# Kernel tuning notes

Hardware: AMD Instinct MI355X
Metric: run time of the kernel (lower is better)

Reference implementation:

```python
"""Two layers of a hybrid diffusion / flow-matching backbone over latent tokens.

Each layer: adaLN-modulated RMSNorm -> one combined input projection whose columns feed
(A) a bidirectional RG-LRU branch (centred depthwise conv, forward + backward real-gated
linear recurrences with separate gate/decay parameters, GeLU gate branch) and
(B) a multi-scale PoolFormer branch (four channel groups, centred windows 2/4/8/16,
mean minus token, per-group linear map, per-channel scale), plus two per-channel sigmoid
branch gates. Each branch is projected to D_MODEL, gated, summed, then one output projection.
Then an adaLN-modulated squared-ReLU MLP. Context tokens pass through the same weights,
modulated by c_ctx, and see only context; latent recurrences start from the final context
state of their direction. One final RMSNorm on the latent stream.

Inputs: x (B, SEQ, D), c (B, D), ctx (B, CTX_LEN, D), c_ctx (D,), per-layer parameters
stacked on a leading DEPTH axis. Output: (B, SEQ, D).
"""
import jax, jax.numpy as jnp
from jax import lax

D_MODEL = 1024
BATCH = 4
SEQ = 4096
DEPTH = 2

GRID_W = 64
CTX_LEN = 256
D_LRU = 1024
LRU_HEADS = 16
LRU_HEAD_DIM = D_LRU // LRU_HEADS
CONV_WIDTH = 4
CONV_PAD = (2, 1)
LRU_C = 8.0
D_POOL = 512
POOL_WINDOWS = (2, 4, 8, 16)
POOL_GROUP = D_POOL // len(POOL_WINDOWS)
D_FF = 4 * D_MODEL
N_BRANCH = 2
D_IN = 2 * D_LRU + D_POOL + N_BRANCH * D_MODEL
IN_SPLITS = (D_LRU, 2 * D_LRU, 2 * D_LRU + D_POOL)
N_MOD = 6
EPS = 1e-6


def rms_norm(x, g):
    xf = x.astype(jnp.float32)
    y = xf * lax.rsqrt(jnp.mean(xf * xf, axis=-1, keepdims=True) + EPS)
    return (y * g.astype(jnp.float32)).astype(x.dtype)


def modulate(x, g, shift, scale):
    return rms_norm(x, g) * (1.0 + scale[:, None, :]) + shift[:, None, :]


def depthwise_conv(u, w, b):
    y = lax.conv_general_dilated(
        u, w[:, None, :].astype(u.dtype), window_strides=(1,), padding=[CONV_PAD],
        dimension_numbers=('NWC', 'WIO', 'NWC'), feature_group_count=u.shape[-1])
    return y + b


def rglru_coeffs(uc, w_r, b_r, w_i, b_i, lam):
    bsz, L, _ = uc.shape
    uh = uc.reshape(bsz, L, LRU_HEADS, LRU_HEAD_DIM)
    r = jax.nn.sigmoid(jnp.einsum('blhd,hde->blhe', uh, w_r).reshape(bsz, L, D_LRU) + b_r)
    i = jax.nn.sigmoid(jnp.einsum('blhd,hde->blhe', uh, w_i).reshape(bsz, L, D_LRU) + b_i)
    log_a = -LRU_C * r.astype(jnp.float32) * jax.nn.softplus(-lam.astype(jnp.float32))
    a = jnp.exp(log_a)
    b = jnp.sqrt(-jnp.expm1(2.0 * log_a)) * (i * uc).astype(jnp.float32)
    return a, b


def linear_scan(a, b, h0, reverse):
    if reverse:
        a, b = jnp.flip(a, axis=1), jnp.flip(b, axis=1)
    b = b.at[:, 0].add(a[:, 0] * h0)

    def combine(e1, e2):
        a1, b1 = e1
        a2, b2 = e2
        return a1 * a2, a2 * b1 + b2

    _, h = lax.associative_scan(combine, (a, b), axis=1)
    if reverse:
        h = jnp.flip(h, axis=1)
    return h


def rglru_bidirectional(u_lat, u_ctx, conv_w, conv_b, w_r, b_r, w_i, b_i, lam):
    uc_l = depthwise_conv(u_lat, conv_w, conv_b)
    uc_c = depthwise_conv(u_ctx, conv_w, conv_b)
    h0 = jnp.zeros((u_ctx.shape[0], D_LRU), jnp.float32)
    out_l = jnp.zeros(uc_l.shape, jnp.float32)
    out_c = jnp.zeros(uc_c.shape, jnp.float32)
    for d, rev in enumerate((False, True)):
        a_c, b_c = rglru_coeffs(uc_c, w_r[d], b_r[d], w_i[d], b_i[d], lam[d])
        h_c = linear_scan(a_c, b_c, h0, rev)
        h_final = h_c[:, 0] if rev else h_c[:, -1]
        a_l, b_l = rglru_coeffs(uc_l, w_r[d], b_r[d], w_i[d], b_i[d], lam[d])
        out_l = out_l + linear_scan(a_l, b_l, h_final, rev)
        out_c = out_c + h_c
    return out_l.astype(u_lat.dtype), out_c.astype(u_ctx.dtype)


def pool_mixer(p, pool_w, pool_scale):
    L = p.shape[-2]
    pf = p.astype(jnp.float32)
    cs = jnp.concatenate([jnp.zeros_like(pf[..., :1, :]), jnp.cumsum(pf, axis=-2)], axis=-2)
    t = jnp.arange(L)
    groups = []
    for gi, w in enumerate(POOL_WINDOWS):
        sl = slice(gi * POOL_GROUP, (gi + 1) * POOL_GROUP)
        lo = jnp.clip(t - w // 2, 0, L)
        hi = jnp.clip(t + w - w // 2, 0, L)
        csg = cs[..., sl]
        mean = (jnp.take(csg, hi, axis=-2) - jnp.take(csg, lo, axis=-2)) / (hi - lo).astype(jnp.float32)[:, None]
        groups.append(mean - pf[..., sl])
    m = jnp.stack(groups, axis=-2)
    y = jnp.einsum('bnlgc,gce->bnlge', m.astype(p.dtype), pool_w)
    return y.reshape(p.shape) * pool_scale


def branch_merge(h_lru, g, p_mixed, gt, w_lru_out, w_pool_out, w_o):
    lru_out = (h_lru * jax.nn.gelu(g)) @ w_lru_out
    pool_out = p_mixed @ w_pool_out
    g_lru, g_pool = jnp.split(jax.nn.sigmoid(gt), N_BRANCH, axis=-1)
    return (g_lru * lru_out + g_pool * pool_out) @ w_o


def sq_relu_mlp(h, w1, w2):
    return jnp.square(jax.nn.relu(h @ w1)) @ w2


def setup_inputs(seed: int = 0) -> dict:
    key = jax.random.key(seed)
    ks = jax.random.split(key, 24)
    f32 = jnp.float32
    D, L_ = D_MODEL, DEPTH

    def nrm(k, shape, scale):
        return jax.random.normal(k, shape, f32) * scale

    u = jax.random.uniform(ks[15], (L_, 2, D_LRU), f32, minval=0.9, maxval=0.999)
    return {
        "x": nrm(ks[0], (BATCH, SEQ, D), 1.0),
        "c": nrm(ks[1], (BATCH, D), 1.0),
        "ctx": nrm(ks[2], (BATCH, CTX_LEN, D), 1.0),
        "c_ctx": nrm(ks[3], (D,), 1.0),
        "w_ada": nrm(ks[4], (L_, D, N_MOD * D), 0.5 * D ** -0.5),
        "b_ada": nrm(ks[5], (L_, N_MOD * D), 0.02),
        "norm1_g": 1.0 + nrm(ks[6], (L_, D), 0.05),
        "norm2_g": 1.0 + nrm(ks[7], (L_, D), 0.05),
        "w_in": nrm(ks[8], (L_, D, D_IN), D ** -0.5),
        "conv_w": nrm(ks[9], (L_, CONV_WIDTH, D_LRU), CONV_WIDTH ** -0.5),
        "conv_b": nrm(ks[10], (L_, D_LRU), 0.02),
        "lru_w_r": nrm(ks[11], (L_, 2, LRU_HEADS, LRU_HEAD_DIM, LRU_HEAD_DIM), LRU_HEAD_DIM ** -0.5),
        "lru_b_r": nrm(ks[12], (L_, 2, D_LRU), 0.02),
        "lru_w_i": nrm(ks[13], (L_, 2, LRU_HEADS, LRU_HEAD_DIM, LRU_HEAD_DIM), LRU_HEAD_DIM ** -0.5),
        "lru_b_i": nrm(ks[14], (L_, 2, D_LRU), 0.02),
        "lru_lambda": jnp.log(u) - jnp.log1p(-u),
        "w_lru_out": nrm(ks[16], (L_, D_LRU, D), D_LRU ** -0.5),
        "pool_w": nrm(ks[17], (L_, len(POOL_WINDOWS), POOL_GROUP, POOL_GROUP), POOL_GROUP ** -0.5),
        "pool_scale": 1.0 + nrm(ks[18], (L_, D_POOL), 0.1),
        "w_pool_out": nrm(ks[19], (L_, D_POOL, D), D_POOL ** -0.5),
        "w_o": nrm(ks[20], (L_, D, D), D ** -0.5),
        "mlp_w1": nrm(ks[21], (L_, D, D_FF), D ** -0.5),
        "mlp_w2": nrm(ks[22], (L_, D_FF, D), D_FF ** -0.5),
        "final_g": 1.0 + nrm(ks[23], (D,), 0.05),
    }


def reference(x, c, ctx, c_ctx, w_ada, b_ada, norm1_g, norm2_g, w_in, conv_w, conv_b,
              lru_w_r, lru_b_r, lru_w_i, lru_b_i, lru_lambda, w_lru_out, pool_w, pool_scale,
              w_pool_out, w_o, mlp_w1, mlp_w2, final_g):
    bsz, seq, _ = x.shape
    rows = seq // GRID_W
    silu_c = jax.nn.silu(c)
    silu_cc = jax.nn.silu(c_ctx)[None]
    for l in range(DEPTH):
        last = l == DEPTH - 1
        shift1, scale1, gate1, shift2, scale2, gate2 = jnp.split(silu_c @ w_ada[l] + b_ada[l], N_MOD, axis=-1)
        cshift1, cscale1, cgate1, cshift2, cscale2, cgate2 = jnp.split(silu_cc @ w_ada[l] + b_ada[l], N_MOD, axis=-1)

        h_l = modulate(x, norm1_g[l], shift1, scale1)
        h_c = modulate(ctx, norm1_g[l], cshift1, cscale1)
        u_l, g_l, p_l, gt_l = jnp.split(h_l @ w_in[l], IN_SPLITS, axis=-1)
        if last:
            u_c = h_c @ w_in[l][:, :D_LRU]
        else:
            u_c, g_c, p_c, gt_c = jnp.split(h_c @ w_in[l], IN_SPLITS, axis=-1)
        hl_lru, hc_lru = rglru_bidirectional(u_l, u_c, conv_w[l], conv_b[l], lru_w_r[l], lru_b_r[l],
                                             lru_w_i[l], lru_b_i[l], lru_lambda[l])
        pm_l = pool_mixer(p_l.reshape(bsz, rows, GRID_W, D_POOL), pool_w[l], pool_scale[l]).reshape(bsz, seq, D_POOL)
        y_l = branch_merge(hl_lru, g_l, pm_l, gt_l, w_lru_out[l], w_pool_out[l], w_o[l])
        x = x + gate1[:, None, :] * y_l
        x = x + gate2[:, None, :] * sq_relu_mlp(modulate(x, norm2_g[l], shift2, scale2), mlp_w1[l], mlp_w2[l])

        if not last:
            pm_c = pool_mixer(p_c[:, None], pool_w[l], pool_scale[l])[:, 0]
            y_c = branch_merge(hc_lru, g_c, pm_c, gt_c, w_lru_out[l], w_pool_out[l], w_o[l])
            ctx = ctx + cgate1[:, None, :] * y_c
            ctx = ctx + cgate2[:, None, :] * sq_relu_mlp(modulate(ctx, norm2_g[l], cshift2, cscale2), mlp_w1[l], mlp_w2[l])
    return rms_norm(x, final_g)
```

## Files before the change

kernel.hip:

```cpp
#include <hip/hip_runtime.h>
#include <hip/hip_cooperative_groups.h>
#include <cstdio>
#include <cstdint>
namespace cg = cooperative_groups;
#ifndef MK_PER_PHASE
#define MK_PER_PHASE 0
#endif
__device__ __forceinline__ int opaque_tid() { int t = threadIdx.x; asm volatile("" : "+v"(t) : : "memory"); return t; }
namespace pg8 {
#define PG8_LAS __attribute__((address_space(3)))
typedef unsigned short bf16_t;
typedef short bf16x8 __attribute__((ext_vector_type(8)));
typedef float f32x4 __attribute__((ext_vector_type(4)));
typedef unsigned u32x4 __attribute__((ext_vector_type(4)));
constexpr int BM = 256, BK = 64, HALF = 128, HTB = HALF * BK * 2  , STAGE_BYTES = 8 * HTB, NXCD = 8, WGM = 8;

__host__ __device__ __forceinline__ int lds_byte(int r, int c) { const int st = (r >> 4) * 2 + (c >> 5), rr = r & 15, cc = c & 31, ob = rr * 64 + cc * 2; return st * 1024 + (ob ^ (((ob >> 9) & 1) << 5)); }
__host__ __device__ __forceinline__ void stage_rc(int b, int& R, int& C) { const int st = b / 1024, sb = b % 1024, swz = sb ^ (((sb >> 9) & 1) << 5); R = (st >> 1) * 16 + swz / 64; C = (st & 1) * 32 + (swz % 64) / 2; }
__host__ __device__ __forceinline__ int perm32(int rho) { const int n = rho >> 4, i = rho & 15; return 8 * (i >> 2) + 4 * n + (i & 3); }

struct Unit { int pm, pn, kb, ks; };
struct Gemm { const bf16_t* A; const bf16_t* Bt; int M, N, K, ld; };

struct StaticOrder {
// ... 7 lines not shown
    }
    __device__ __forceinline__ void a_ready(const Unit&) const {}
    __device__ __forceinline__ void done(const Unit&) const {}
};
struct SplitOrder {
    int nN, nS, ksl, ntot, G, c;
    __host__ __device__ void init(int M, int N, int Kfull, int ksl_, int G_, int c_) { nN = N / BM; nS = Kfull / ksl_; ksl = ksl_; ntot = (M / BM) * nN * nS; G = G_; c = c_; }
    __host__ __device__ bool next(int i, Unit& u) const { const int j = i * G + c; if (j >= ntot) return false; const int ks = j % nS, t = j / nS; u.pn = t % nN; u.pm = t / nN; u.kb = ks * ksl; u.ks = ks; return true; }
    __device__ __forceinline__ void a_ready(const Unit&) const {}
    __device__ __forceinline__ void done(const Unit&) const {}
};
__device__ __forceinline__ unsigned cvt_pk_bf16(float lo, float hi) { unsigned r; asm volatile("v_cvt_pk_bf16_f32 %0, %1, %2" : "=v"(r) : "v"(lo), "v"(hi)); return r; }
__device__ __forceinline__ float bf_lo(unsigned w) { return __uint_as_float(w << 16); }
__device__ __forceinline__ float bf_hi(unsigned w) { return __uint_as_float(w & 0xffff0000u); }
__device__ __forceinline__ float sigm(float x) { return __builtin_amdgcn_rcpf(1.0f + __expf(-x)); }

struct EpiSplit {
    static constexpr bool PERM = true, AFTER_DRAIN = false;
    bf16_t *U, *G, *P, *GT;
    __device__ __forceinline__ void operator()(const f32x4 (&acc)[2][2][4][2], const Unit& u, int wr, int wc, int fr, int fq) const {
        bf16_t* base; int ldc, colt;
        if (u.pn < 4) { base = U; ldc = 1024; colt = u.pn * 256; }
        else if (u.pn < 8) { base = G; ldc = 1024; colt = (u.pn - 4) * 256; }
        else if (u.pn < 10) { base = P; ldc = 512; colt = (u.pn - 8) * 256; }
        else { base = GT; ldc = 2048; colt = (u.pn - 10) * 256; }
        const int row0 = u.pm * BM + wr * 64 + fr, col0 = colt + wc * 32 + 8 * fq;
#pragma unroll
        for (int ai = 0; ai < 2; ++ai)
#pragma unroll
            for (int m = 0; m < 4; ++m) { bf16_t* rowp = base + (size_t)(row0 + ai * HALF + m * 16) * ldc + col0;
#pragma unroll
                for (int bj = 0; bj < 2; ++bj) { const f32x4 v0 = acc[ai][bj][m][0], v1 = acc[ai][bj][m][1];
                    u32x4 w; w.x = cvt_pk_bf16(v0[0], v0[1]); w.y = cvt_pk_bf16(v0[2], v0[3]); w.z = cvt_pk_bf16(v1[0], v1[1]); w.w = cvt_pk_bf16(v1[2], v1[3]);
                    *(u32x4*)(rowp + bj * HALF) = w; } }
    }
};
template <int MODE> struct EpiGate {
    static constexpr bool PERM = true, AFTER_DRAIN = false;
    bf16_t* Z; const bf16_t* GT;
    __device__ __forceinline__ void operator()(const f32x4 (&acc)[2][2][4][2], const Unit& u, int wr, int wc, int fr, int fq) const {
        const int row0 = u.pm * BM + wr * 64 + fr, col0 = u.pn * BM + wc * 32 + 8 * fq;
#pragma unroll
        for (int ai = 0; ai < 2; ++ai)
#pragma unroll
            for (int m = 0; m < 4; ++m) { const size_t row = (size_t)(row0 + ai * HALF + m * 16);
#pragma unroll
                for (int bj = 0; bj < 2; ++bj) { const int col = col0 + bj * HALF;
                    const u32x4 gt = *(const u32x4*)(GT + row * 2048 + (MODE == 0 ? 1024 : 0) + col);
                    f32x4 v0 = acc[ai][bj][m][0], v1 = acc[ai][bj][m][1];
                    v0[0] *= sigm(bf_lo(gt.x)); v0[1] *= sigm(bf_hi(gt.x)); v0[2] *= sigm(bf_lo(gt.y)); v0[3] *= sigm(bf_hi(gt.y));
                    v1[0] *= sigm(bf_lo(gt.z)); v1[1] *= sigm(bf_hi(gt.z)); v1[2] *= sigm(bf_lo(gt.w)); v1[3] *= sigm(bf_hi(gt.w));
                    u32x4* zp = (u32x4*)(Z + row * 1024 + col);
                    if (MODE == 1) { const u32x4 z = *zp;
                        v0[0] += bf_lo(z.x); v0[1] += bf_hi(z.x); v0[2] += bf_lo(z.y); v0[3] += bf_hi(z.y);
                        v1[0] += bf_lo(z.z); v1[1] += bf_hi(z.z); v1[2] += bf_lo(z.w); v1[3] += bf_hi(z.w); }
                    u32x4 w; w.x = cvt_pk_bf16(v0[0], v0[1]); w.y = cvt_pk_bf16(v0[2], v0[3]); w.z = cvt_pk_bf16(v1[0], v1[1]); w.w = cvt_pk_bf16(v1[2], v1[3]);
                    *zp = w; }
                asm volatile("" ::: "memory"); }
    }
};
struct EpiRes {
    static constexpr bool PERM = false, AFTER_DRAIN = false;
    const float* srcL; const float* srcC; float* dstL; float* dstC; const float* gate;
    __device__ __forceinline__ void operator()(const f32x4 (&acc)[2][2][4][2], const Unit& u, int wr, int wc, int fr, int fq) const {
        const bool lat = u.pm < 64;
        const size_t tb = (size_t)(lat ? u.pm : u.pm - 64) * 256 * 1024;
        const float* src = (lat ? srcL : srcC) + tb; float* dst = (lat ? dstL : dstC) + tb;
        const float* gv = gate + (lat ? (u.pm >> 4) : 4) * 6144;
        const int rl0 = wr * 64 + fr, col0 = u.pn * BM + wc * 32 + 4 * fq;
        f32x4 g[2][2];
#pragma unroll
        for (int bj = 0; bj < 2; ++bj)
#pragma unroll
            for (int n = 0; n < 2; ++n) g[bj][n] = *(const f32x4*)(gv + col0 + bj * HALF + n * 16);
#pragma unroll
        for (int ai = 0; ai < 2; ++ai)
#pragma unroll
            for (int m = 0; m < 4; ++m) { const size_t off = (size_t)(rl0 + ai * HALF + m * 16) * 1024 + col0;
#pragma unroll
                for (int bj = 0; bj < 2; ++bj)
#pragma unroll
                    for (int n = 0; n < 2; ++n) { const f32x4 s = *(const f32x4*)(src + off + bj * HALF + n * 16);
                        *(f32x4*)(dst + off + bj * HALF + n * 16) = s + g[bj][n] * acc[ai][bj][m][n]; }
                asm volatile("" ::: "memory"); }
    }
};
struct EpiSqRelu {
    static constexpr bool PERM = true, AFTER_DRAIN = false;
    bf16_t* F; int ldc;
    __device__ __forceinline__ void operator()(const f32x4 (&acc)[2][2][4][2], const Unit& u, int wr, int wc, int fr, int fq) const {
        const int row0 = u.pm * BM + wr * 64 + fr, col0 = u.pn * BM + wc * 32 + 8 * fq;
#pragma unroll
        for (int ai = 0; ai < 2; ++ai)
#pragma unroll
            for (int m = 0; m < 4; ++m) { bf16_t* rowp = F + (size_t)(row0 + ai * HALF + m * 16) * ldc + col0;
#pragma unroll
                for (int bj = 0; bj < 2; ++bj) { f32x4 v0 = acc[ai][bj][m][0], v1 = acc[ai][bj][m][1];
#pragma unroll
                    for (int j = 0; j < 4; ++j) { const float a0 = fmaxf(v0[j], 0.f), a1 = fmaxf(v1[j], 0.f); v0[j] = a0 * a0; v1[j] = a1 * a1; }
                    u32x4 w; w.x = cvt_pk_bf16(v0[0], v0[1]); w.y = cvt_pk_bf16(v0[2], v0[3]); w.z = cvt_pk_bf16(v1[0], v1[1]); w.w = cvt_pk_bf16(v1[2], v1[3]);
                    *(u32x4*)(rowp + bj * HALF) = w; } }
    }
};

struct EpiSlab {
    static constexpr bool PERM = false, AFTER_DRAIN = false;
    float* slab;
    __device__ __forceinline__ void operator()(const f32x4 (&acc)[2][2][4][2], const Unit& u, int wr, int wc, int fr, int fq) const {
        float* p0 = slab + ((size_t)u.ks * 1024 + u.pm * BM + wr * 64 + fr) * 1024 + u.pn * BM + wc * 32 + 4 * fq;
#pragma unroll
        for (int ai = 0; ai < 2; ++ai)
#pragma unroll
            for (int m = 0; m < 4; ++m) { float* rowp = p0 + (size_t)(ai * HALF + m * 16) * 1024;
#pragma unroll
                for (int bj = 0; bj < 2; ++bj)
#pragma unroll
                    for (int n = 0; n < 2; ++n) *(f32x4*)(rowp + bj * HALF + n * 16) = acc[ai][bj][m][n]; }
    }
};

template <class Epi, class Sched, bool ALIGN_EPI = false, bool SP2 = false>
__device__ __forceinline__ void gemm_phase(PG8_LAS unsigned char* lds, const Gemm g, const Sched& S, const Epi& E) {
    const int tid = opaque_tid(), wid = __builtin_amdgcn_readfirstlane(tid >> 6), lane = tid & 63, wr = wid >> 2, wc = wid & 3, fr = lane & 15, fq = lane >> 4;
    const int K = g.ld, nt = g.K / BK;
    unsigned voffA[2], voffB[2];
#pragma unroll
    for (int i = 0; i < 2; ++i) { int R, C; stage_rc(tid * 16 + i * 8192, R, C); const int Rb = Epi::PERM ? ((R & ~31) + perm32(R & 31)) : R;
        voffA[i] = (unsigned)(R * K + C) * 2u; voffB[i] = (unsigned)(Rb * K + C) * 2u; }
    const size_t kstep = (size_t)(BK * 2);
    const size_t hstep = (size_t)HALF * K * 2;
    const size_t tstep = 2 * hstep;
    const unsigned ldsw = (unsigned)wid * 1024u;
    const int aoff = lds_byte(wr * 64 + fr, fq * 8), boff = lds_byte(wc * 32 + fr, fq * 8);
#define PG8_SA(b, h) (((b) * 2 + (h)) * HTB)
#define PG8_SB(b, h) ((4 + (b) * 2 + (h)) * HTB)
#define PG8_STAGE(bufoff, gbase, voff) do { _Pragma("unroll") for (int _i = 0; _i < 2; ++_i) \
        __builtin_amdgcn_global_load_lds((const unsigned*)((const char*)(gbase) + (voff)[_i]), (PG8_LAS unsigned*)(lds + (bufoff) + ldsw + _i * 8192), 16, 0, 0); } while (0)
#define PG8_LDA(dst, b, h) do { _Pragma("unroll") for (int m = 0; m < 4; ++m) _Pragma("unroll") for (int k = 0; k < 2; ++k) dst[m][k] = *(const PG8_LAS bf16x8*)(lds + PG8_SA(b, h) + aoff + m * 2048 + k * 1024); } while (0)
#define PG8_LDB(dst, b, h) do { _Pragma("unroll") for (int n = 0; n < 2; ++n) _Pragma("unroll") for (int k = 0; k < 2; ++k) dst[n][k] = *(const PG8_LAS bf16x8*)(lds + PG8_SB(b, h) + boff + n * 2048 + k * 1024); } while (0)
#define PG8_MMA(ai, bj, At, Bt) do { __builtin_amdgcn_s_setprio(1); _Pragma("unroll") for (int m = 0; m < 4; ++m) _Pragma("unroll") for (int n = 0; n < 2; ++n) _Pragma("unroll") for (int k = 0; k < 2; ++k) \
        acc[ai][bj][m][n] = __builtin_amdgcn_mfma_f32_16x16x32_bf16(Bt[n][k], At[m][k], acc[ai][bj][m][n], 0, 0, 0); __builtin_amdgcn_s_setprio(0); } while (0)
#define PG8_WAIT_V(n) asm volatile("s_waitcnt vmcnt(" #n ")" ::: "memory")
#define PG8_WAIT_L(n) asm volatile("s_waitcnt lgkmcnt(" #n ")" ::: "memory")
#define PG8_BAR __builtin_amdgcn_s_barrier()
#define PG8_SCHED __builtin_amdgcn_sched_barrier(0)
    Unit cur, nxt; int ui = 0;
    if (!S.next(0, cur)) return;
    f32x4 acc[2][2][4][2];
#pragma unroll
    for (int a = 0; a < 2; ++a)
#pragma unroll
        for (int b = 0; b < 2; ++b)
#pragma unroll
            for (int m = 0; m < 4; ++m)
#pragma unroll
                for (int n = 0; n < 2; ++n) acc[a][b][m][n] = (f32x4){0.f, 0.f, 0.f, 0.f};
    bf16x8 At[4][2], B0[2][2], B1[2][2];
    const char* cA = (const char*)g.A + (size_t)cur.pm * tstep + (size_t)cur.kb * 2; const char* cB = (const char*)g.Bt + (size_t)cur.pn * tstep + (size_t)cur.kb * 2;
    S.a_ready(cur);
    if constexpr (SP2) {
        PG8_STAGE(PG8_SB(0, 0), cB, voffB); PG8_STAGE(PG8_SB(0, 1), cB + hstep, voffB); PG8_STAGE(PG8_SA(0, 0), cA, voffA); PG8_STAGE(PG8_SA(0, 1), cA + hstep, voffA);
        if (wr == 1) PG8_BAR;
        PG8_WAIT_V(2); PG8_BAR;
        PG8_STAGE(PG8_SB(1, 0), cB + kstep, voffB); PG8_STAGE(PG8_SA(1, 0), cA + kstep, voffA); PG8_STAGE(PG8_SB(1, 1), cB + hstep + kstep, voffB);
        PG8_WAIT_V(6); PG8_BAR;
    } else {
        PG8_STAGE(PG8_SB(0, 0), cB, voffB); PG8_STAGE(PG8_SA(0, 0), cA, voffA); PG8_STAGE(PG8_SB(0, 1), cB + hstep, voffB); PG8_STAGE(PG8_SA(0, 1), cA + hstep, voffA);
// ... 231 lines not shown
#pragma unroll
      for (int p = 0; p < 8; ++p) { const int piece = p * 64 + lane, row = piece >> 3, c = piece & 7, off = row * 128 + ((c ^ (row & 7)) * 16);
          *(LAS u32x4*)(wl + off) = v0[p]; *(LAS u32x4*)(wl + 8192 + off) = v1[p]; } }
    float brr[2], bii[2], sp[2], s[2], AT[2];
#pragma unroll
    for (int nb = 0; nb < 2; ++nb) { const int ch = h * 64 + nb * 32 + l31;
        brr[nb] = -1.44269504f * a.in[I_BR][ld * D + ch]; bii[nb] = -1.44269504f * a.in[I_BI][ld * D + ch];
        const float lam = a.in[I_LAM][ld * D + ch]; sp[nb] = (-8.0f * 1.44269504f) * (fmaxf(-lam, 0.f) + log1pf(__expf(-fabsf(lam))));
        AT[nb] = 1.f; s[nb] = PASSB ? ((const float*)(a.ws + WS_CARRY))[(size_t)((b * 2 + DIR) * NQ + q) * 1024 + ch] : 0.f; }
    asm volatile("s_waitcnt lgkmcnt(0)" ::: "memory"); __builtin_amdgcn_wave_barrier();
    u32x4 ur[4][4];
#define LOADU(tokv) do { _Pragma("unroll") for (int j_ = 0; j_ < 4; ++j_) { const int tc_ = min(max((tokv) - 2 + j_, 0), L - 1); \
        _Pragma("unroll") for (int ks_ = 0; ks_ < 4; ++ks_) ur[ks_][j_] = *(const u32x4*)(U + (size_t)tc_ * D + ks_ * 16); } } while (0)
#ifndef SCAN_PREFETCH
#define SCAN_PREFETCH 0
#endif
    if (SCAN_PREFETCH) LOADU(t0 + (DIR ? (NSUB - 1) * 32 : 0) + l31);
#pragma unroll 1
    for (int k = 0; k < NSUB; ++k) {
        const int tsub = t0 + (DIR ? NSUB - 1 - k : k) * 32, tok = tsub + l31;
        bf16x8 af[4];
        if (!SCAN_PREFETCH) { LOADU(tok); __builtin_amdgcn_sched_barrier(0); }
#pragma unroll
        for (int ks = 0; ks < 4; ++ks) { const int c0 = ks * 16 + lh * 8;
            f32x4 u0 = *(const LAS f32x4*)(cwl + 256 + c0), u1 = *(const LAS f32x4*)(cwl + 256 + c0 + 4);
#pragma unroll
            for (int j = 0; j < 4; ++j) { const int tt = tok - 2 + j; const bool ok = (tt >= 0 && tt < L); u32x4 uv = ur[ks][j];
                uv.x = ok ? uv.x : 0u; uv.y = ok ? uv.y : 0u; uv.z = ok ? uv.z : 0u; uv.w = ok ? uv.w : 0u;
                const f32x4 w0 = *(const LAS f32x4*)(cwl + j * 64 + c0), w1 = *(const LAS f32x4*)(cwl + j * 64 + c0 + 4);
                u0.x = fmaf(w0.x, bf_lo(uv.x), u0.x); u0.y = fmaf(w0.y, bf_hi(uv.x), u0.y); u0.z = fmaf(w0.z, bf_lo(uv.y), u0.z); u0.w = fmaf(w0.w, bf_hi(uv.y), u0.w);
                u1.x = fmaf(w1.x, bf_lo(uv.z), u1.x); u1.y = fmaf(w1.y, bf_hi(uv.z), u1.y); u1.z = fmaf(w1.z, bf_lo(uv.w), u1.z); u1.w = fmaf(w1.w, bf_hi(uv.w), u1.w); }
            u32x4 o; o.x = cvt_pk_bf16(u0.x, u0.y); o.y = cvt_pk_bf16(u0.z, u0.w); o.z = cvt_pk_bf16(u1.x, u1.y); o.w = cvt_pk_bf16(u1.z, u1.w);
            af[ks] = __builtin_bit_cast(bf16x8, o); }
        __builtin_amdgcn_sched_barrier(0);
        if (SCAN_PREFETCH) { const int kn = k < NSUB - 1 ? k + 1 : k; LOADU(t0 + (DIR ? NSUB - 1 - kn : kn) * 32 + l31); }
        __builtin_amdgcn_sched_barrier(0);
        unsigned cur[16];
        if (PASSB && DIR == 1) {
#pragma unroll
            for (int i = 0; i < 16; ++i) { cur[i] = st[0][i];
#pragma unroll
                for (int d = 0; d + 1 < NSUB; ++d) st[d][i] = st[d + 1][i]; } }
        float gall[2][16]; unsigned outp[2][8];
        LAS unsigned char* tile = wl + SCW_TILE; const int r8 = lane >> 3, c8 = lane & 7;
        if (PASSB && DIR == 1) {
            const bf16* Grow = (const bf16*)(a.ws + WS_G) + (size_t)(seqbase + tsub + r8) * D + h * 64 + c8 * 8;
            u32x4 gq[4];
#pragma unroll
            for (int gi = 0; gi < 4; ++gi) gq[gi] = *(const u32x4*)(Grow + (size_t)(8 * gi) * D);
#pragma unroll
            for (int gi = 0; gi < 4; ++gi) { *(LAS u32x4*)(tile + r8 * 128 + c8 * 16) = gq[gi];
#pragma unroll
                for (int nb2 = 0; nb2 < 2; ++nb2)
#pragma unroll
                    for (int j = 0; j < 4; ++j) gall[nb2][4 * gi + j] = __uint_as_float((unsigned)(*(const LAS unsigned short*)(tile + (4 * lh + j) * 128 + (nb2 * 32 + l31) * 2)) << 16); } }
#pragma unroll
        for (int nb = 0; nb < 2; ++nb) {
            __builtin_amdgcn_sched_barrier(0);
            const size_t cbase = (size_t)(seqbase + tsub + 4 * lh) * D + h * 64 + nb * 32 + l31;
            bf16* HL = (bf16*)(a.ws + WS_H) + cbase; const bf16* Gp = (const bf16*)(a.ws + WS_G) + cbase;
            float hfv[16], gv[16];
            if (PASSB && DIR == 1) {
#pragma unroll
                for (int reg = 0; reg < 16; ++reg) { gv[reg] = gall[nb][reg];
                    hfv[reg] = (reg & 1) ? bf_hi(cur[nb * 8 + (reg >> 1)]) : bf_lo(cur[nb * 8 + (reg >> 1)]); } }
            f32x16 ar, ai, au;
#pragma unroll
            for (int i = 0; i < 16; ++i) { ar[i] = 0.f; ai[i] = 0.f; au[i] = 0.f; }
            const int row = nb * 32 + l31;
#pragma unroll
            for (int ks = 0; ks < 4; ++ks) {
                const int idx = row - (ks * 16 + lh * 8);
                const unsigned one = (idx >= 0 && idx < 8) ? (0x3F80u << ((idx & 1) * 16)) : 0u; const int dw = idx >> 1;
                u32x4 idv; idv.x = dw == 0 ? one : 0u; idv.y = dw == 1 ? one : 0u; idv.z = dw == 2 ? one : 0u; idv.w = dw == 3 ? one : 0u;
                const int woff = row * 128 + (((ks * 2 + lh) ^ (row & 7)) * 16);
                const bf16x8 wr = *(const LAS bf16x8*)(wl + woff), wi = *(const LAS bf16x8*)(wl + 8192 + woff);
                ar = __builtin_amdgcn_mfma_f32_32x32x16_bf16(af[ks], wr, ar, 0, 0, 0);
                ai = __builtin_amdgcn_mfma_f32_32x32x16_bf16(af[ks], wi, ai, 0, 0, 0);
                if ((ks >> 1) == nb) au = __builtin_amdgcn_mfma_f32_32x32x16_bf16(af[ks], __builtin_bit_cast(bf16x8, idv), au, 0, 0, 0); }
#pragma unroll
            for (int reg = 0; reg < 16; ++reg) {
                const float r = __builtin_amdgcn_rcpf(1.0f + __builtin_amdgcn_exp2f(fmaf(ar[reg], -1.44269504f, brr[nb])));
                const float ig = __builtin_amdgcn_rcpf(1.0f + __builtin_amdgcn_exp2f(fmaf(ai[reg], -1.44269504f, bii[nb])));
                const float av = __builtin_amdgcn_exp2f(r * sp[nb]), mult = __builtin_amdgcn_sqrtf(fmaf(-av, av, 1.0f));
                ar[reg] = av; ai[reg] = (mult * ig) * au[reg]; }
            float gA[4], gB[4], pA[4], pB[4], sIn[4];
#pragma unroll
            for (int gi = 0; gi < 4; ++gi) { const int j0 = DIR ? 3 : 0; float A = ar[4 * gi + j0], B = ai[4 * gi + j0];
#pragma unroll
                for (int jj = 1; jj < 4; ++jj) { const int j = DIR ? 3 - jj : jj; B = ar[4 * gi + j] * B + ai[4 * gi + j]; A *= ar[4 * gi + j]; }
                gA[gi] = A; gB[gi] = B; }
#pragma unroll
            for (int gi = 0; gi < 4; ++gi) { pA[gi] = __shfl_xor(gA[gi], 32); pB[gi] = __shfl_xor(gB[gi], 32); sIn[gi] = 0.f; }
            float st = s[nb];
#pragma unroll
            for (int g = 0; g < 8; ++g) { const int gg = DIR ? 7 - g : g, gi = gg >> 1; const bool own = (lh == (gg & 1));
                const float Ag = own ? gA[gi] : pA[gi], Bg = own ? gB[gi] : pB[gi];
                sIn[gi] = own ? st : sIn[gi]; st = Ag * st + Bg; if (!PASSB) AT[nb] *= Ag; }
            s[nb] = st;
            if (PASSB) {
#pragma unroll
                for (int gi = 0; gi < 4; ++gi) { float hc = sIn[gi];
#pragma unroll
                    for (int jj = 0; jj < 4; ++jj) { const int j = DIR ? 3 - jj : jj, reg = 4 * gi + j; hc = ar[reg] * hc + ai[reg];
                        const size_t o = (size_t)(8 * gi + j) * D;
                        if (DIR == 0) ar[reg] = hc;
                        else ar[reg] = (hfv[reg] + hc) * gelu_tanh(gv[reg]); } }
#pragma unroll
                for (int p = 0; p < 8; ++p) { const unsigned pk = cvt_pk_bf16(ar[2 * p], ar[2 * p + 1]); if (DIR == 0) cur[nb * 8 + p] = pk; else outp[nb][p] = pk; }
            }
        }
        if (PASSB && DIR == 0) {
#pragma unroll
            for (int i = 0; i < 16; ++i) {
#pragma unroll
                for (int d = NSUB - 1; d > 0; --d) st[d][i] = st[d - 1][i];
                st[0][i] = cur[i]; } }
        if (PASSB && DIR == 1) {
            bf16* HLrow = (bf16*)(a.ws + WS_H) + (size_t)(seqbase + tsub + r8) * D + h * 64 + c8 * 8;
#pragma unroll
            for (int gi = 0; gi < 4; ++gi) {
#pragma unroll
                for (int nb2 = 0; nb2 < 2; ++nb2)
#pragma unroll
                    for (int j = 0; j < 4; ++j) { const unsigned pk = outp[nb2][2 * gi + (j >> 1)];
                        *(LAS unsigned short*)(tile + (4 * lh + j) * 128 + (nb2 * 32 + l31) * 2) = (unsigned short)((j & 1) ? (pk >> 16) : (pk & 0xffffu)); }
                const u32x4 row = *(const LAS u32x4*)(tile + r8 * 128 + c8 * 16);
                *(u32x4*)(HLrow + (size_t)(8 * gi) * D) = row; } }
    }
#undef LOADU
    if (!PASSB) {
#pragma unroll
        for (int nb = 0; nb < 2; ++nb) { float* sm = (float*)(a.ws + WS_SUMM) + ((size_t)((b * 2 + DIR) * NQ + q) * 2) * 1024 + h * 64 + nb * 32 + l31;
            if (lh == 0) { sm[0] = AT[nb]; sm[1024] = s[nb]; } }
    }
    asm volatile("s_waitcnt lgkmcnt(0)" ::: "memory"); __builtin_amdgcn_wave_barrier();
}
template <bool PASSB>
__device__ __forceinline__ void scan_task(const Args& a, LAS unsigned char* lds, int l, int item, int wave, int lane) {
    int b, chunk, h, seqbase, L, q;
    if (item < NLAT) { b = item / (NCL * 16); const int rem = item % (NCL * 16); chunk = rem >> 4; h = rem & 15; seqbase = b * SEQ; L = SEQ; q = NCC + chunk; }
    else { const int it = item - NLAT; b = it / (NCC * 16); const int rem = it % (NCC * 16); chunk = rem >> 4; h = rem & 15; seqbase = ML + b * CTX; L = CTX; q = chunk; }
    LAS unsigned char* wl = lds + wave * SCW_WAVE; LAS float* cwl = (LAS float*)(wl + 16384);
    { const float* cw = a.in[I_CONVW] + (size_t)l * 4 * D + h * 64;
#pragma unroll
      for (int j = 0; j < 4; ++j) cwl[j * 64 + lane] = cw[j * D + lane];
      cwl[256 + lane] = a.in[I_CONVB][l * D + h * 64 + lane]; }
    unsigned st[NSUB][16];
#pragma unroll
    for (int d = 0; d < NSUB; ++d)
#pragma unroll
        for (int i = 0; i < 16; ++i) st[d][i] = 0u;
    scan_sweep<PASSB, 0>(a, wl, l, b, q, h, seqbase, L, chunk * TCH, lane, st);
    scan_sweep<PASSB, 1>(a, wl, l, b, q, h, seqbase, L, chunk * TCH, lane, st);
}
__device__ __forceinline__ void carry_phase(const Args& a) {
    const float* sm = (const float*)(a.ws + WS_SUMM); float* cr = (float*)(a.ws + WS_CARRY);
    const int tid = opaque_tid();
    for (int idx = blockIdx.x * 64 + tid; tid < 64 && idx < NB * 2 * 1024; idx += gridDim.x * 64) {
        const int chn = idx & 1023, bd = idx >> 10, dir = bd & 1;
        const float* s0 = sm + (size_t)bd * NQ * 2048 + chn; float* c0 = cr + (size_t)bd * NQ * 1024 + chn;
        float hs = 0.f;
#pragma unroll 2
        for (int k = 0; k < NQ; ++k) { int q;
            if (dir == 0) q = k; else q = (k < NCC) ? NCC - 1 - k : (NQ - 1 - (k - NCC));
            c0[(size_t)q * 1024] = hs; hs = s0[(size_t)q * 2048] * hs + s0[(size_t)q * 2048 + 1024]; }
    }
}
constexpr int PL_PF = 0  , PL_MB = 40960  , PL_MROW = 272;
__device__ __forceinline__ void pool_item(const Args& a, LAS unsigned char* lds, int l, int item) {
    const int tid = opaque_tid(), lane = tid & 63, wave = __builtin_amdgcn_readfirstlane(tid >> 6);
    int g, R0, L, t0;
    if (item < 1024) { g = item & 3; R0 = (item >> 2) * 64; L = 64; t0 = 0; }
    else { const int it = item - 1024; g = it & 3; const int blk = (it >> 2) & 3, b = it >> 4; R0 = ML + b * CTX; L = CTX; t0 = blk * 64; }
    const bf16* P = (const bf16*)(a.ws + WS_P); LAS float* pf = (LAS float*)(lds + PL_PF);
    for (int idx = tid; idx < 1280; idx += 512) { const int row = idx >> 4, c8 = (idx & 15) * 8, tt = t0 - 8 + row;
        if (tt >= 0 && tt < L) { const u32x4 v = *(const u32x4*)(P + (size_t)(R0 + tt) * D_POOL + g * 128 + c8);
            *(LAS f32x4*)(pf + row * 128 + c8) = (f32x4){bf_lo(v.x), bf_hi(v.x), bf_lo(v.y), bf_hi(v.y)}; *(LAS f32x4*)(pf + row * 128 + c8 + 4) = (f32x4){bf_lo(v.z), bf_hi(v.z), bf_lo(v.w), bf_hi(v.w)}; } }
    __syncthreads();
    { const int c = tid & 127, tq = tid >> 7, hw = 1 << g;
      for (int k = 0; k < 16; ++k) { const int t = tq * 16 + k, tt = t0 + t; const int lo = max(tt - hw, 0), hi = min(tt + hw, L); float s = 0.f;
#pragma unroll
          for (int u = 0; u < 16; ++u) { const int uu = min(lo + u, hi - 1); const float v = pf[(uu - t0 + 8) * 128 + c]; s += (lo + u < hi) ? v : 0.f; }
          const float mval = s / (float)(hi - lo) - pf[(t + 8) * 128 + c];
          *(LAS unsigned short*)(lds + PL_MB + t * PL_MROW + c * 2) = (unsigned short)(cvt_pk_bf16(mval, 0.f) & 0xffffu); } }
    __syncthreads();
    { const int mblk = wave & 1, nblk = wave >> 1, l31 = lane & 31, lh = lane >> 5, e = nblk * 32 + l31;
      const bf16* pw = (const bf16*)(a.ws + WS_PW) + ((size_t)(l * 4 + g) * 128 + e) * 128 + lh * 8;
      f32x16 acc;
#pragma unroll
      for (int i = 0; i < 16; ++i) acc[i] = 0.f;
#pragma unroll
      for (int ks = 0; ks < 8; ++ks) { const bf16x8 af = *(const LAS bf16x8*)(lds + PL_MB + (mblk * 32 + l31) * PL_MROW + (ks * 16 + lh * 8) * 2); const bf16x8 bw = *(const bf16x8*)(pw + ks * 16);
          acc = __builtin_amdgcn_mfma_f32_32x32x16_bf16(af, bw, acc, 0, 0, 0); }
      const float scl = a.in[I_POOLS][l * D_POOL + g * 128 + e];
      LAS unsigned short* ot = (LAS unsigned short*)(lds + PL_PF);
#pragma unroll
      for (int reg = 0; reg < 16; ++reg) { const int t = mblk * 32 + (reg & 3) + 8 * (reg >> 2) + 4 * lh; ot[t * 128 + e] = (unsigned short)cvt_pk_bf16(acc[reg] * scl, 0.f); } }
    __syncthreads();
    { bf16* PM = (bf16*)(a.ws + WS_PM) + (size_t)(R0 + t0) * D_POOL + g * 128;
#pragma unroll
      for (int i = 0; i < 2; ++i) { const int idx = tid + 512 * i, row = idx >> 4, c16 = idx & 15;
          *(u32x4*)(PM + (size_t)row * D_POOL + c16 * 8) = *(const LAS u32x4*)(lds + PL_PF + row * 256 + c16 * 16); } }
    __syncthreads();
}
#define XB_TMO      128
#define XB_XCNT(j)  (256  + 64 * (j))
#define XB_XSUB(j)  (1280 + 64 * (j))
#define XB_XGEN(j)  (2304 + 64 * (j))
#define XB_TOP      3328
#define XB_TOPGEN   3392
#define XCD_BAR_WORDS 3456
#define XB_SPIN_CAP (1u << 18)

__device__ __forceinline__ unsigned xb_ld(unsigned* p)              { return __hip_atomic_load(p, __ATOMIC_RELAXED, __HIP_MEMORY_SCOPE_AGENT); }
__device__ __forceinline__ unsigned xb_add(unsigned* p, unsigned v) { return __hip_atomic_fetch_add(p, v, __ATOMIC_RELAXED, __HIP_MEMORY_SCOPE_AGENT); }
__device__ __forceinline__ unsigned xb_xcc_id() { return (unsigned)__builtin_amdgcn_s_getreg((3 << 11) | 20) & 0xFu; }
#define XB_SPIN(cond, bar) do { unsigned _sp = 0; while (cond) { __builtin_amdgcn_s_sleep(1); \
    if ((++_sp & 255u) == 0u) { if (xb_ld(&(bar)[XB_TMO])) break; if (_sp > XB_SPIN_CAP) { atomicAdd(&(bar)[XB_TMO], 1u); break; } } } } while (0)

struct XcdBarrier {
    unsigned* bar; unsigned x;
    volatile LAS unsigned* st;
};

__device__ __forceinline__ XcdBarrier xcd_barrier_post(unsigned* bar, volatile LAS unsigned* st) {
    XcdBarrier b; b.bar = bar; b.x = xb_xcc_id(); b.st = st;
    if (threadIdx.x == 0) (void)xb_add(&bar[XB_XCNT(b.x)], 1u);
    return b;
}
__device__ __forceinline__ void xcd_barrier_complete(unsigned* bar, unsigned x, unsigned& nloc, unsigned& nx) {
    const unsigned G = gridDim.x * gridDim.y * gridDim.z;
    unsigned sum, cnt, mine, sp = 0u;
    for (;;) {
        sum = 0u; cnt = 0u; mine = 0u;
#pragma unroll
        for (unsigned j = 0; j < 16; ++j) { const unsigned c = xb_ld(&bar[XB_XCNT(j)]); sum += c; cnt += (c > 0u) ? 1u : 0u; mine = (j == x) ? c : mine; }
        if (sum == G) break;
        __builtin_amdgcn_s_sleep(1);
        if ((++sp & 255u) == 0u) { if (xb_ld(&bar[XB_TMO])) break; if (sp > XB_SPIN_CAP) { atomicAdd(&bar[XB_TMO], 1u); break; } }
    }
    nloc = mine > 0u ? mine : 1u; nx = cnt > 0u ? cnt : 1u;
}

__device__ __forceinline__ void xcd_barrier(const XcdBarrier& b) {
    asm volatile("s_waitcnt vmcnt(0)" ::: "memory");
    __syncthreads();
    if (threadIdx.x == 0) {
        unsigned* bar = b.bar;
        __builtin_amdgcn_s_waitcnt(0);
        unsigned nloc = b.st[0], nx = b.st[1];
        if (nloc == 0u) { xcd_barrier_complete(bar, b.x, nloc, nx); b.st[0] = nloc; b.st[1] = nx; }
        const unsigned old = xb_add(&bar[XB_XSUB(b.x)], 1u);
        const unsigned gen = old / nloc;
        if (old + 1u == (gen + 1u) * nloc) {
            __builtin_amdgcn_fence(__ATOMIC_RELEASE, "agent");
            asm volatile("s_waitcnt vmcnt(0)" ::: "memory");
            const unsigned og = xb_add(&bar[XB_TOP], 1u);
            const unsigned tg = og / nx;
            if (og + 1u == (tg + 1u) * nx) xb_add(&bar[XB_TOPGEN], 1u);
            else XB_SPIN(xb_ld(&bar[XB_TOPGEN]) == tg, bar);
            __builtin_amdgcn_fence(__ATOMIC_ACQUIRE, "agent");
            xb_add(&bar[XB_XGEN(b.x)], 1u);
            asm volatile("s_waitcnt vmcnt(0)" ::: "memory");
        } else {
            XB_SPIN(xb_ld(&bar[XB_XGEN(b.x)]) == gen, bar);
            __builtin_amdgcn_fence(__ATOMIC_ACQUIRE, "agent");
            asm volatile("s_waitcnt vmcnt(0)" ::: "memory");
// ... 143 lines not shown
```

Baseline: 1.832 ms.

## Use sliding-window sums in pool mixer and batch its global loads

The pool mixer's windowed mean changes from recomputing a 16-tap sum per token to a running sum updated by adding and subtracting one element per step. Out-of-range tokens are zero-filled from clamped loads, so all three global loads can be issued before any LDS store. The division by the window count becomes a reciprocal multiply. The residual-gate epilogue keeps its compiler memory barrier only once per four rows, and the RG-LRU gate math gets scheduling barriers on intermediates. The running sum and approximate reciprocal can shift rounding slightly, and the pool mixer is likely a small share of total runtime.

```diff
diff --git a/kernel.hip b/kernel.hip
--- a/kernel.hip
+++ b/kernel.hip
@@ -113,7 +113,7 @@
 #pragma unroll
                     for (int n = 0; n < 2; ++n) { const f32x4 s = *(const f32x4*)(src + off + bj * HALF + n * 16);
                         *(f32x4*)(dst + off + bj * HALF + n * 16) = s + g[bj][n] * acc[ai][bj][m][n]; }
-                asm volatile("" ::: "memory"); }
+                if (m == 3) asm volatile("" ::: "memory"); }
     }
 };
 struct EpiSqRelu {
@@ -511,8 +511,10 @@
             for (int reg = 0; reg < 16; ++reg) {
                 const float r = __builtin_amdgcn_rcpf(1.0f + __builtin_amdgcn_exp2f(fmaf(ar[reg], -1.44269504f, brr[nb])));
                 const float ig = __builtin_amdgcn_rcpf(1.0f + __builtin_amdgcn_exp2f(fmaf(ai[reg], -1.44269504f, bii[nb])));
-                const float av = __builtin_amdgcn_exp2f(r * sp[nb]), mult = __builtin_amdgcn_sqrtf(fmaf(-av, av, 1.0f));
-                ar[reg] = av; ai[reg] = (mult * ig) * au[reg]; }
+                float rs = r * sp[nb]; asm volatile("" : "+v"(rs));
+                const float av = __builtin_amdgcn_exp2f(rs); float om = fmaf(-av, av, 1.0f); asm volatile("" : "+v"(om));
+                float bq = (__builtin_amdgcn_sqrtf(om) * ig) * au[reg]; asm volatile("" : "+v"(bq));
+                ar[reg] = av; ai[reg] = bq; }
             float gA[4], gB[4], pA[4], pB[4], sIn[4];
 #pragma unroll
             for (int gi = 0; gi < 4; ++gi) { const int j0 = DIR ? 3 : 0; float A = ar[4 * gi + j0], B = ai[4 * gi + j0];
@@ -603,16 +605,24 @@
     if (item < 1024) { g = item & 3; R0 = (item >> 2) * 64; L = 64; t0 = 0; }
     else { const int it = item - 1024; g = it & 3; const int blk = (it >> 2) & 3, b = it >> 4; R0 = ML + b * CTX; L = CTX; t0 = blk * 64; }
     const bf16* P = (const bf16*)(a.ws + WS_P); LAS float* pf = (LAS float*)(lds + PL_PF);
-    for (int idx = tid; idx < 1280; idx += 512) { const int row = idx >> 4, c8 = (idx & 15) * 8, tt = t0 - 8 + row;
-        if (tt >= 0 && tt < L) { const u32x4 v = *(const u32x4*)(P + (size_t)(R0 + tt) * D_POOL + g * 128 + c8);
-            *(LAS f32x4*)(pf + row * 128 + c8) = (f32x4){bf_lo(v.x), bf_hi(v.x), bf_lo(v.y), bf_hi(v.y)}; *(LAS f32x4*)(pf + row * 128 + c8 + 4) = (f32x4){bf_lo(v.z), bf_hi(v.z), bf_lo(v.w), bf_hi(v.w)}; } }
+    { u32x4 v[3];
+#pragma unroll
+      for (int i = 0; i < 3; ++i) { const int idx = min(tid + 512 * i, 1279), row = idx >> 4, c8 = (idx & 15) * 8, tt = t0 - 8 + row, tc = min(max(tt, 0), L - 1);
+          v[i] = *(const u32x4*)(P + (size_t)(R0 + tc) * D_POOL + g * 128 + c8);
+          const bool ok = (tt == tc); v[i].x = ok ? v[i].x : 0u; v[i].y = ok ? v[i].y : 0u; v[i].z = ok ? v[i].z : 0u; v[i].w = ok ? v[i].w : 0u; }
+#pragma unroll
+      for (int i = 0; i < 3; ++i) { const int idx = tid + 512 * i, row = idx >> 4, c8 = (idx & 15) * 8;
+          if (idx < 1280) { *(LAS f32x4*)(pf + row * 128 + c8) = (f32x4){bf_lo(v[i].x), bf_hi(v[i].x), bf_lo(v[i].y), bf_hi(v[i].y)}; *(LAS f32x4*)(pf + row * 128 + c8 + 4) = (f32x4){bf_lo(v[i].z), bf_hi(v[i].z), bf_lo(v[i].w), bf_hi(v[i].w)}; } } }
     __syncthreads();
     { const int c = tid & 127, tq = tid >> 7, hw = 1 << g;
-      for (int k = 0; k < 16; ++k) { const int t = tq * 16 + k, tt = t0 + t; const int lo = max(tt - hw, 0), hi = min(tt + hw, L); float s = 0.f;
-#pragma unroll
-          for (int u = 0; u < 16; ++u) { const int uu = min(lo + u, hi - 1); const float v = pf[(uu - t0 + 8) * 128 + c]; s += (lo + u < hi) ? v : 0.f; }
-          const float mval = s / (float)(hi - lo) - pf[(t + 8) * 128 + c];
-          *(LAS unsigned short*)(lds + PL_MB + t * PL_MROW + c * 2) = (unsigned short)(cvt_pk_bf16(mval, 0.f) & 0xffffu); } }
+      const LAS float* pc = pf + c; const int tb = tq * 16; float s = 0.f;
+#pragma unroll
+      for (int u = 0; u < 16; ++u) { const int r = min(tb + 8 - hw + u, tb + 8 + hw - 1); const float v = pc[r * 128]; s += (u < 2 * hw) ? v : 0.f; }
+#pragma unroll
+      for (int k = 0; k < 16; ++k) { const int t = tb + k, tt = t0 + t; const int cnt = min(tt + hw, L) - max(tt - hw, 0);
+          const float mval = s * __builtin_amdgcn_rcpf((float)cnt) - pc[(t + 8) * 128];
+          *(LAS unsigned short*)(lds + PL_MB + t * PL_MROW + c * 2) = (unsigned short)cvt_pk_bf16(mval, 0.f);
+          if (k < 15) s += pc[(t + 8 + hw) * 128] - pc[(t + 8 - hw) * 128]; } }
     __syncthreads();
     { const int mblk = wave & 1, nblk = wave >> 1, l31 = lane & 31, lh = lane >> 5, e = nblk * 32 + l31;
       const bf16* pw = (const bf16*)(a.ws + WS_PW) + ((size_t)(l * 4 + g) * 128 + e) * 128 + lh * 8;
```

Result: faster. 1.742 ms (-4.9%).
